# Kernel tuning notes

Measured on AMD Instinct MI355X. Metric: run time of the kernel, lower is better.

The kernel has to match this reference:

```python
import math
import jax, jax.numpy as jnp
from jax import lax
import numpy as np

D_MODEL = 1024
BATCH = 8
SEQ = 8192
DEPTH = 2

PLE_DIM = 256
D_FF = 2816
DA_QK_DIM = 64
DA_V_DIM = 2 * DA_QK_DIM
DA_HEADS = (D_MODEL // 2) // DA_V_DIM
DA_WIDTH = DA_HEADS * DA_V_DIM
SSM_GROUP = 16
SSM_WIDTH = D_MODEL // 4
SSM_GROUPS = SSM_WIDTH // SSM_GROUP
SSM_STATE = 64
SA_HEAD_DIM = 64
SA_WIDTH = D_MODEL // 4
SA_HEADS = SA_WIDTH // SA_HEAD_DIM
IDX_HEADS = 8
IDX_DIM = 32
TOPK_MAX = 256
REL_BUCKETS = 32
REL_MAX_DIST = 128
N_ATT_HEADS = DA_HEADS + SA_HEADS
Q_BLOCK = 128
D_MIX = DA_WIDTH + SSM_WIDTH + SA_WIDTH
ALPHA = (2 * DEPTH) ** 0.25
BETA = (8 * DEPTH) ** -0.25
LN_EPS = 1e-5
IN_SIZES = (DA_HEADS * 2 * DA_QK_DIM, DA_HEADS * 2 * DA_QK_DIM, DA_HEADS * DA_V_DIM,
            SSM_WIDTH,
            SA_HEADS * SA_HEAD_DIM, SA_HEAD_DIM, SA_HEAD_DIM,
            IDX_HEADS * IDX_DIM, IDX_DIM, IDX_HEADS)
IN_COLS = sum(IN_SIZES)


def layer_norm(x, g, b):
    xf = x.astype(jnp.float32)
    mu = xf.mean(-1, keepdims=True)
    var = jnp.square(xf - mu).mean(-1, keepdims=True)
    return ((xf - mu) * lax.rsqrt(var + LN_EPS) * g + b).astype(x.dtype)


def rms_norm(x, g):
    xf = x.astype(jnp.float32)
    return (xf * lax.rsqrt(jnp.mean(xf * xf, -1, keepdims=True) + LN_EPS) * g).astype(x.dtype)


def swiglu(x, w_gate, w_up, w_down):
    return (jax.nn.silu(x @ w_gate) * (x @ w_up)) @ w_down


def t5_bucket(rel):
    n = jnp.maximum(rel, 0)
    max_exact = REL_BUCKETS // 2
    nf = jnp.maximum(n, 1).astype(jnp.float32)
    large = max_exact + (jnp.log(nf / max_exact) / math.log(REL_MAX_DIST / max_exact)
                         * (REL_BUCKETS - max_exact)).astype(jnp.int32)
    large = jnp.minimum(large, REL_BUCKETS - 1)
    return jnp.where(n < max_exact, n, large)


def diff_attention(q, k, v, lam, bias_table):
    bsz, L, H = q.shape[0], q.shape[1], q.shape[2]
    nb = L // Q_BLOCK
    scale = DA_QK_DIM ** -0.5
    key_pos = jnp.arange(L)
    q_blocks = q.reshape(bsz, nb, Q_BLOCK, H, 2, DA_QK_DIM).swapaxes(0, 1)

    def block(args):
        qb, start = args
        qpos = start + jnp.arange(Q_BLOCK)
        rel = qpos[:, None] - key_pos[None, :]
        bias = bias_table[t5_bucket(rel)].transpose(2, 0, 1).astype(jnp.float32)
        s = jnp.einsum('bqhcd,bshcd->bhcqs', qb, k).astype(jnp.float32) * scale + bias[None, :, None]
        s = jnp.where(rel >= 0, s, -jnp.inf)
        pr = jax.nn.softmax(s, axis=-1)
        a = (pr[:, :, 0] - lam * pr[:, :, 1]).astype(v.dtype)
        return jnp.einsum('bhqs,bshe->bqhe', a, v)

    o = lax.map(block, (q_blocks, jnp.arange(nb) * Q_BLOCK))
    return o.swapaxes(0, 1).reshape(bsz, L, H, DA_V_DIM)


def _ssm_combine(e1, e2):
    a1r, a1i, b1r, b1i = e1
    a2r, a2i, b2r, b2i = e2
    return (a2r * a1r - a2i * a1i, a2r * a1i + a2i * a1r,
            a2r * b1r - a2i * b1i + b2r, a2r * b1i + a2i * b1r + b2i)


def s5_ssm(u, lam_re, lam_im, log_dt, b_re, b_im, c_re, c_im, d_skip, w_glu):
    f32 = jnp.float32
    bsz, L, _ = u.shape
    ug = u.reshape(bsz, L, SSM_GROUPS, SSM_GROUP).astype(f32)
    dt = jnp.exp(log_dt.astype(f32))[:, None]
    lr, li = lam_re.astype(f32), lam_im.astype(f32)
    mag = jnp.exp(lr * dt)
    ab_re, ab_im = mag * jnp.cos(li * dt), mag * jnp.sin(li * dt)
    den = lr * lr + li * li
    nr, ni = ab_re - 1.0, ab_im
    f_re, f_im = (nr * lr + ni * li) / den, (ni * lr - nr * li) / den
    br, bi = b_re.astype(f32), b_im.astype(f32)
    bb_re = f_re[..., None] * br - f_im[..., None] * bi
    bb_im = f_re[..., None] * bi + f_im[..., None] * br
    bu_re = jnp.einsum('gpc,blgc->blgp', bb_re, ug)
    bu_im = jnp.einsum('gpc,blgc->blgp', bb_im, ug)
    a_re = jnp.broadcast_to(ab_re, bu_re.shape)
    a_im = jnp.broadcast_to(ab_im, bu_re.shape)
    _, _, x_re, x_im = lax.associative_scan(_ssm_combine, (a_re, a_im, bu_re, bu_im), axis=1)
    y = (jnp.einsum('gcp,blgp->blgc', c_re.astype(f32), x_re)
         - jnp.einsum('gcp,blgp->blgc', c_im.astype(f32), x_im))
    y = y + d_skip.astype(f32).reshape(SSM_GROUPS, SSM_GROUP) * ug
    y = jax.nn.gelu(y.reshape(bsz, L, SSM_WIDTH))
    y = y * jax.nn.sigmoid(y @ w_glu.astype(f32))
    return y.astype(u.dtype)


def dsa_attention(q, k, v, qi, ki, wi, bias_table):
    bsz, L = q.shape[0], q.shape[1]
    topk = min(TOPK_MAX, L // 4)
    nb = L // Q_BLOCK
    key_pos = jnp.arange(L)
    scale = SA_HEAD_DIM ** -0.5
    w_scale = IDX_HEADS ** -0.5 * IDX_DIM ** -0.5

    def to_blocks(a):
        return a.reshape(bsz, nb, Q_BLOCK, *a.shape[2:]).swapaxes(0, 1)

    def block(args):
        qb, qib, wib, start = args
        qpos = start + jnp.arange(Q_BLOCK)
        iscore = jax.nn.relu(jnp.einsum('bqhd,bsd->bqhs', qib, ki).astype(jnp.float32))
        iscore = jnp.einsum('bqhs,bqh->bqs', iscore, wib.astype(jnp.float32) * w_scale)
        iscore = jnp.where(key_pos[None, :] <= qpos[:, None], iscore, -jnp.inf)
        _, idx = lax.top_k(iscore, topk)
        k_sel = jax.vmap(lambda kk, ii: kk[ii])(k, idx)
        v_sel = jax.vmap(lambda vv, ii: vv[ii])(v, idx)
        rel = qpos[None, :, None] - idx
        bias = bias_table[t5_bucket(rel)].transpose(0, 3, 1, 2).astype(jnp.float32)
        s = jnp.einsum('bqhd,bqkd->bhqk', qb, k_sel).astype(jnp.float32) * scale + bias
        s = jnp.where((rel >= 0)[:, None], s, -jnp.inf)
        pr = jax.nn.softmax(s, axis=-1).astype(v.dtype)
        return jnp.einsum('bhqk,bqkd->bqhd', pr, v_sel)

    o = lax.map(block, (to_blocks(q), to_blocks(qi), to_blocks(wi), jnp.arange(nb) * Q_BLOCK))
    return o.swapaxes(0, 1).reshape(bsz, L, SA_WIDTH)


def hybrid_mixer(x, w_in, w_o, lam_q1, lam_k1, lam_q2, lam_k2, lam_init, subln_g,
                 ssm_lam_re, ssm_lam_im, ssm_log_dt, ssm_b_re, ssm_b_im, ssm_c_re, ssm_c_im,
                 ssm_d, ssm_w_glu, rel_bias):
    bsz, L, _ = x.shape
    h = x @ w_in
    offsets = [int(o) for o in np.cumsum(IN_SIZES)[:-1]]
    da_q, da_k, da_v, ssm_u, sa_q, sa_k, sa_v, ix_q, ix_k, ix_w = jnp.split(h, offsets, axis=-1)
    lam = (jnp.exp(jnp.sum(lam_q1.astype(jnp.float32) * lam_k1))
           - jnp.exp(jnp.sum(lam_q2.astype(jnp.float32) * lam_k2)) + lam_init)
    o_da = diff_attention(da_q.reshape(bsz, L, DA_HEADS, 2, DA_QK_DIM),
                          da_k.reshape(bsz, L, DA_HEADS, 2, DA_QK_DIM),
                          da_v.reshape(bsz, L, DA_HEADS, DA_V_DIM),
                          lam, rel_bias[:, :DA_HEADS])
    o_da = (rms_norm(o_da, subln_g) * (1.0 - lam_init)).reshape(bsz, L, DA_WIDTH)
    o_ssm = s5_ssm(ssm_u, ssm_lam_re, ssm_lam_im, ssm_log_dt, ssm_b_re, ssm_b_im,
                   ssm_c_re, ssm_c_im, ssm_d, ssm_w_glu)
    o_sa = dsa_attention(sa_q.reshape(bsz, L, SA_HEADS, SA_HEAD_DIM), sa_k, sa_v,
                         ix_q.reshape(bsz, L, IDX_HEADS, IDX_DIM), ix_k, ix_w,
                         rel_bias[:, DA_HEADS:])
    return jnp.concatenate([o_da, o_ssm, o_sa], axis=-1) @ w_o


def setup_inputs(seed: int = 0) -> dict:
    key = jax.random.key(seed)
    ks = iter(jax.random.split(key, 40))
    f32 = jnp.float32

    def nrm(shape, scale):
        return jax.random.normal(next(ks), shape, f32) * scale

    def gain(shape):
        return 1.0 + nrm(shape, 0.02)

    N = DEPTH
    n_idx = jnp.arange(SSM_STATE, dtype=f32)
    log_dt = jax.random.uniform(next(ks), (N, SSM_GROUPS), f32, math.log(1e-3), math.log(1e-1))
    return {
        'x': nrm((BATCH, SEQ, D_MODEL), 1.0),
        'p': nrm((DEPTH, BATCH, SEQ, PLE_DIM), 1.0),
        'rel_bias': nrm((REL_BUCKETS, N_ATT_HEADS), 0.5),
        'ffn1_w_gate': nrm((N, D_MODEL, D_FF), D_MODEL ** -0.5),
        'ffn1_w_up': nrm((N, D_MODEL, D_FF), D_MODEL ** -0.5),
        'ffn1_w_down': nrm((N, D_FF, D_MODEL), D_FF ** -0.5 * BETA),
        'ln1_g': gain((N, D_MODEL)),
        'ln1_b': nrm((N, D_MODEL), 0.02),
        'w_in': nrm((N, D_MODEL, IN_COLS), D_MODEL ** -0.5),
        'w_o': nrm((N, D_MIX, D_MODEL), D_MIX ** -0.5 * BETA),
        'da_lam_q1': nrm((N, DA_QK_DIM), 0.1),
        'da_lam_k1': nrm((N, DA_QK_DIM), 0.1),
        'da_lam_q2': nrm((N, DA_QK_DIM), 0.1),
        'da_lam_k2': nrm((N, DA_QK_DIM), 0.1),
        'da_subln_g': gain((N, DA_V_DIM)),
        'ssm_lam_re': -0.5 + nrm((N, SSM_GROUPS, SSM_STATE), 0.01),
        'ssm_lam_im': jnp.pi * n_idx + nrm((N, SSM_GROUPS, SSM_STATE), 0.01),
        'ssm_log_dt': log_dt,
        'ssm_b_re': nrm((N, SSM_GROUPS, SSM_STATE, SSM_GROUP), (2.0 * SSM_GROUP) ** -0.5),
        'ssm_b_im': nrm((N, SSM_GROUPS, SSM_STATE, SSM_GROUP), (2.0 * SSM_GROUP) ** -0.5),
        'ssm_c_re': nrm((N, SSM_GROUPS, SSM_GROUP, SSM_STATE), SSM_STATE ** -0.5),
        'ssm_c_im': nrm((N, SSM_GROUPS, SSM_GROUP, SSM_STATE), SSM_STATE ** -0.5),
        'ssm_d': nrm((N, SSM_WIDTH), 1.0),
        'ssm_w_glu': nrm((N, SSM_WIDTH, SSM_WIDTH), SSM_WIDTH ** -0.5),
        'ln2_g': gain((N, D_MODEL)),
        'ln2_b': nrm((N, D_MODEL), 0.02),
# ... rest of the reference not shown
```

## Files before the change

### kernel.hip

```cpp
#include <hip/hip_runtime.h>
#include <hip/hip_cooperative_groups.h>
#include <stdint.h>
#include <math.h>
#include <stdio.h>
#include <string.h>
namespace cg = cooperative_groups;

#ifndef MULTI_LAUNCH
#define MULTI_LAUNCH 0
#endif

typedef unsigned short u16;
typedef __attribute__((ext_vector_type(8))) short bf16x8;
typedef __attribute__((ext_vector_type(4))) short s16x4;
typedef __attribute__((ext_vector_type(16))) float f32x16;
typedef __attribute__((ext_vector_type(4))) unsigned u32x4;
typedef __attribute__((ext_vector_type(2))) unsigned u32x2;

#define DI __device__ __forceinline__
#define MFMA32(a, b, c) __builtin_amdgcn_mfma_f32_32x32x16_bf16((a), (b), (c), 0, 0, 0)

constexpr int T_ = 65536;
constexpr int L_ = 8192;
constexpr int D_ = 1024;
// ... 217 lines not shown
    const int gi = (l * 16 + g) * 64 + p;
    const double lr = INP(P, 15)[gi], li = INP(P, 16)[gi];
    const double dt = exp((double)INP(P, 17)[l * 16 + g]);
    const double mag = exp(lr * dt);
    const double ar = mag * cos(li * dt), ai = mag * sin(li * dt);
    const double mag5 = exp(512.0 * lr * dt);
    const double a5r = mag5 * cos(512.0 * li * dt), a5i = mag5 * sin(512.0 * li * dt);
    ((float4*)(ws + OFF_COEFA))[gi] = make_float4((float)ar, (float)ai, (float)a5r, (float)a5i);
    const double den = lr * lr + li * li, nr = ar - 1.0, ni = ai;
    const double fr = (nr * lr + ni * li) / den, fi = (ni * lr - nr * li) / den;
    float2* cb = (float2*)(ws + OFF_COEFB) + (size_t)gi * 16;
    for (int c = 0; c < 16; c++) {
      const double br = INP(P, 18)[(size_t)gi * 16 + c], bi = INP(P, 19)[(size_t)gi * 16 + c];
      cb[c] = make_float2((float)(fr * br - fi * bi), (float)(fr * bi + fi * br));
    }
  }
  if (gt < 8 * 129) {
    const int hd = (int)gt / 129, n = (int)gt - hd * 129;
    int bk = n;
    if (n >= 16) { bk = 16 + (int)(log((double)n / 16.0) / log(8.0) * 16.0); bk = bk < 31 ? bk : 31; }
    ((float*)(ws + OFF_BIAS))[gt] = INP(P, 2)[bk * 8 + hd];
  }
  if (gt < 2) {
    const int l = (int)gt;
    float s1 = 0.f, s2 = 0.f;
    for (int i = 0; i < 64; i++) { s1 += INP(P, 10)[l * 64 + i] * INP(P, 11)[l * 64 + i]; s2 += INP(P, 12)[l * 64 + i] * INP(P, 13)[l * 64 + i]; }
    const float lam_init = 0.8f - 0.6f * expf(-0.3f * (float)l);
    ((float*)(ws + OFF_LAM))[l] = expf(s1) - expf(s2) + lam_init;
  }
}

DI void phase_ffn_up(const u16* __restrict__ Xb, const u16* __restrict__ Wgu, u16* __restrict__ H, int bid, int nb, u16* sm) {
  const int lane = tidx() & 63, wave = tidx() >> 6, wm = wave >> 1, wn = wave & 1, r = lane & 31, hh = lane >> 5;
  gemm_phase(512, 44, 1024, 1024, 1024,
    [&](int tm) { return Xb + (size_t)tm * 128 * 1024; }, [&](int tn) { return Wgu + (size_t)tn * 128 * 1024; },
    [&](f32x16 (&acc)[2][2], int tm, int tn) {
      const int j = tn * 64 + wn * 32 + r;
#pragma unroll
      for (int mi = 0; mi < 2; mi++)
#pragma unroll
        for (int i = 0; i < 16; i++) {
          const int row = tm * 128 + wm * 64 + mi * 32 + crow(i, hh);
          const float g = acc[mi][0][i], u = acc[mi][1][i];
          H[(size_t)row * FF_ + j] = f2bf(g * sigmoidf_(g) * u);
        }
    }, bid, nb, sm);
}

DI void phase_ffn_down(const u16* __restrict__ H, const u16* __restrict__ Wd, const float* xin, float* xout, const u16* __restrict__ ple, int bid, int nb, u16* sm) {
  const int lane = tidx() & 63, wave = tidx() >> 6, wm = wave >> 1, wn = wave & 1, r = lane & 31, hh = lane >> 5;
  gemm_phase(512, 8, FF_, FF_, FF_,
    [&](int tm) { return H + (size_t)tm * 128 * FF_; }, [&](int tn) { return Wd + (size_t)tn * 128 * FF_; },
    [&](f32x16 (&acc)[2][2], int tm, int tn) {
#pragma unroll
      for (int mi = 0; mi < 2; mi++)
#pragma unroll
        for (int ni = 0; ni < 2; ni++)
#pragma unroll
          for (int i = 0; i < 16; i++) {
            const size_t o = (size_t)(tm * 128 + wm * 64 + mi * 32 + crow(i, hh)) * 1024 + tn * 128 + wn * 64 + ni * 32 + r;
            float v = ALPHA_ * xin[o] + 0.5f * acc[mi][ni][i];
            if (ple) v += bf2f(ple[o]);
            xout[o] = v;
          }
    }, bid, nb, sm);
}

DI void phase_w_o(const u16* __restrict__ CC, const u16* __restrict__ Wo, float* x, int bid, int nb, u16* sm) {
  const int lane = tidx() & 63, wave = tidx() >> 6, wm = wave >> 1, wn = wave & 1, r = lane & 31, hh = lane >> 5;
  gemm_phase(512, 8, 1024, 1024, 1024,
    [&](int tm) { return CC + (size_t)tm * 128 * 1024; }, [&](int tn) { return Wo + (size_t)tn * 128 * 1024; },
    [&](f32x16 (&acc)[2][2], int tm, int tn) {
#pragma unroll
      for (int mi = 0; mi < 2; mi++)
#pragma unroll
        for (int ni = 0; ni < 2; ni++)
#pragma unroll
          for (int i = 0; i < 16; i++) {
            const size_t o = (size_t)(tm * 128 + wm * 64 + mi * 32 + crow(i, hh)) * 1024 + tn * 128 + wn * 64 + ni * 32 + r;
            x[o] = ALPHA_ * x[o] + acc[mi][ni][i];
          }
    }, bid, nb, sm);
}

DI void phase_glu(const u16* __restrict__ Yg, const u16* __restrict__ Wglu, u16* __restrict__ CC, int bid, int nb, u16* sm) {
  const int lane = tidx() & 63, wave = tidx() >> 6, wm = wave >> 1, wn = wave & 1, r = lane & 31, hh = lane >> 5;
  gemm_phase(512, 2, 256, 256, 256,
    [&](int tm) { return Yg + (size_t)tm * 128 * 256; }, [&](int tn) { return Wglu + (size_t)tn * 128 * 256; },
    [&](f32x16 (&acc)[2][2], int tm, int tn) {
#pragma unroll
      for (int mi = 0; mi < 2; mi++)
#pragma unroll
        for (int ni = 0; ni < 2; ni++)
#pragma unroll
          for (int i = 0; i < 16; i++) {
            const int row = tm * 128 + wm * 64 + mi * 32 + crow(i, hh), col = tn * 128 + wn * 64 + ni * 32 + r;
            const float y = bf2f(Yg[(size_t)row * 256 + col]);
            CC[(size_t)row * 1024 + 512 + col] = f2bf(y * sigmoidf_(acc[mi][ni][i]));
          }
    }, bid, nb, sm);
}

DI void phase_ple(const u16* __restrict__ Xb, const u16* __restrict__ Wpg, const u16* __restrict__ Pb, const u16* __restrict__ Wpp, u16* ple, int bid, int nb, u16* sm) {
  const int lane = tidx() & 63, wave = tidx() >> 6, wm = wave >> 1, wn = wave & 1, r = lane & 31, hh = lane >> 5;
  gemm_phase(512, 8, 1024, 1024, 1024,
    [&](int tm) { return Xb + (size_t)tm * 128 * 1024; }, [&](int tn) { return Wpg + (size_t)tn * 128 * 1024; },
    [&](f32x16 (&acc)[2][2], int tm, int tn) {
#pragma unroll
      for (int mi = 0; mi < 2; mi++)
#pragma unroll
        for (int ni = 0; ni < 2; ni++)
#pragma unroll
          for (int i = 0; i < 16; i++) {
            const size_t o = (size_t)(tm * 128 + wm * 64 + mi * 32 + crow(i, hh)) * 1024 + tn * 128 + wn * 64 + ni * 32 + r;
            ple[o] = f2bf(sigmoidf_(acc[mi][ni][i]));
          }
    }, bid, nb, sm);
  gemm_phase(512, 8, 256, 256, 256,
    [&](int tm) { return Pb + (size_t)tm * 128 * 256; }, [&](int tn) { return Wpp + (size_t)tn * 128 * 256; },
    [&](f32x16 (&acc)[2][2], int tm, int tn) {
#pragma unroll
      for (int mi = 0; mi < 2; mi++)
#pragma unroll
        for (int ni = 0; ni < 2; ni++)
#pragma unroll
          for (int i = 0; i < 16; i++) {
            const size_t o = (size_t)(tm * 128 + wm * 64 + mi * 32 + crow(i, hh)) * 1024 + tn * 128 + wn * 64 + ni * 32 + r;
            ple[o] = f2bf(acc[mi][ni][i] * bf2f(ple[o]));
          }
    }, bid, nb, sm);
}

DI void phase_w_in(const u16* __restrict__ Xb, const u16* __restrict__ Win, char* mb, int bid, int nb, u16* sm) {
  const int lane = tidx() & 63, wave = tidx() >> 6, wm = wave >> 1, wn = wave & 1, r = lane & 31, hh = lane >> 5;
  u16* Qd = (u16*)(mb + M_QD); u16* Kd = (u16*)(mb + M_KD); u16* Vt = (u16*)(mb + M_VT); float* U = (float*)(mb + M_U);
  u16* Qs = (u16*)(mb + M_QS); u16* Qi = (u16*)(mb + M_QI); u16* Ks = (u16*)(mb + M_KS); u16* Vs = (u16*)(mb + M_VS);
  u16* Ki = (u16*)(mb + M_KI); float* Wi = (float*)(mb + M_WI);
  gemm_phase(512, 20, 1024, 1024, 1024,
    [&](int tm) { return Xb + (size_t)tm * 128 * 1024; }, [&](int tn) { return Win + (size_t)tn * 128 * 1024; },
    [&](f32x16 (&acc)[2][2], int tm, int tn) {
#pragma unroll
    for (int ni = 0; ni < 2; ni++) {
      const int c0 = tn * 128 + wn * 64 + ni * 32;
      const int c = c0 + r;
#pragma unroll
      for (int mi = 0; mi < 2; mi++) {
        const int rowb = tm * 128 + wm * 64 + mi * 32;
        if (c0 >= 1024 && c0 < 1536) {
          const int cc = c - 1024, head = cc >> 7, dv = cc & 127;
          const int b = rowb >> 13, t0 = rowb & 8191;
#pragma unroll
          for (int g4 = 0; g4 < 4; g4++) {
            uint2 v = make_uint2(pack2(acc[mi][ni][4 * g4], acc[mi][ni][4 * g4 + 1]), pack2(acc[mi][ni][4 * g4 + 2], acc[mi][ni][4 * g4 + 3]));
            *(uint2*)(Vt + ((size_t)((b * 4 + head) * 128 + dv)) * L_ + t0 + 8 * g4 + 4 * hh) = v;
          }
        } else {
#pragma unroll
          for (int i = 0; i < 16; i++) {
            const size_t row = rowb + crow(i, hh);
            const float v = acc[mi][ni][i];
            if (c0 < 512) Qd[row * 512 + c] = f2bf(v);
            else if (c0 < 1024) Kd[row * 512 + (c - 512)] = f2bf(v);
            else if (c0 < 1792) U[row * 256 + (c - 1536)] = v;
            else if (c0 < 2048) Qs[row * 256 + (c - 1792)] = f2bf(v);
            else if (c0 < 2112) Ks[row * 64 + (c - 2048)] = f2bf(v);
            else if (c0 < 2176) Vs[row * 64 + (c - 2112)] = f2bf(v);
            else if (c0 < 2432) Qi[row * 256 + (c - 2176)] = f2bf(v);
            else if (c0 < 2464) Ki[row * 32 + (c - 2432)] = f2bf(v);
            else if (c0 == 2464) { if (r < 8) Wi[row * 8 + r] = v * 0.0625f; }
          }
        }
      }
    }
  }, bid, nb, sm);
}

DI void phase_ln(float* x, u16* __restrict__ xb, const float* __restrict__ g, const float* __restrict__ bta, int bid, int nb) {
  const int lane = tidx() & 63, wave = tidx() >> 6;
  float4 gg[4], bb[4];
#pragma unroll
  for (int i = 0; i < 4; i++) { gg[i] = *(const float4*)(g + i * 256 + lane * 4); bb[i] = *(const float4*)(bta + i * 256 + lane * 4); }
  for (int row = bid * 4 + wave; row < T_; row += nb * 4) {
    float4 v[4];
#pragma unroll
    for (int i = 0; i < 4; i++) v[i] = *(const float4*)(x + (size_t)row * 1024 + i * 256 + lane * 4);
    float s = 0.f;
#pragma unroll
    for (int i = 0; i < 4; i++) s += v[i].x + v[i].y + v[i].z + v[i].w;
    const float mu = wave_sum(s) * (1.f / 1024.f);
    float q = 0.f;
#pragma unroll
    for (int i = 0; i < 4; i++) { v[i].x -= mu; v[i].y -= mu; v[i].z -= mu; v[i].w -= mu; q += v[i].x * v[i].x + v[i].y * v[i].y + v[i].z * v[i].z + v[i].w * v[i].w; }
    const float rs = rsqrtf(wave_sum(q) * (1.f / 1024.f) + LN_EPS_);
#pragma unroll
    for (int i = 0; i < 4; i++) {
      float4 o;
      o.x = v[i].x * rs * gg[i].x + bb[i].x; o.y = v[i].y * rs * gg[i].y + bb[i].y;
      o.z = v[i].z * rs * gg[i].z + bb[i].z; o.w = v[i].w * rs * gg[i].w + bb[i].w;
      *(float4*)(x + (size_t)row * 1024 + i * 256 + lane * 4) = o;
      *(uint2*)(xb + (size_t)row * 1024 + i * 256 + lane * 4) = make_uint2(pack2(o.x, o.y), pack2(o.z, o.w));
    }
  }
}

DI float gelu_tanh(float x) { const float u = 0.7978845608028654f * (x + 0.044715f * x * x * x); return 0.5f * x * (1.f + tanhf(u)); }

template <bool OUT>
DI void ssm_scan(const Params& P, int layer, int widx, char* mb) {
  const int lane = tidx() & 63;
  const int b = widx >> 8, g = (widx >> 4) & 15, ch = widx & 15;
  const int gi = (layer * 16 + g) * 64 + lane;
  const float4 ca = ((const float4*)(WS(P) + OFF_COEFA))[gi];
  const float2* cbp = (const float2*)(WS(P) + OFF_COEFB) + (size_t)gi * 16;
  float bre[16], bim[16];
#pragma unroll
  for (int c = 0; c < 16; c++) { float2 t = cbp[c]; bre[c] = t.x; bim[c] = t.y; }
  const float* U = (const float*)(mb + M_U);
  float2* Send = (float2*)(mb + M_SEND);
  const size_t sbase = (size_t)((b * 16 + g) * 16) * 64 + lane;
  float xr = 0.f, xi = 0.f;
  float cre[16], cim[16];
  float dsk = 0.f;
  int mych = 0;
  if (OUT) {
    for (int j = 0; j < ch; j++) {
      const float2 e = Send[sbase + (size_t)j * 64];
      const float nr = ca.z * xr - ca.w * xi + e.x, ni = ca.z * xi + ca.w * xr + e.y;
      xr = nr; xi = ni;
    }
#pragma unroll
    for (int c = 0; c < 16; c++) {
      cre[c] = INP(P, 20)[((size_t)(layer * 16 + g) * 16 + c) * 64 + lane];
      cim[c] = INP(P, 21)[((size_t)(layer * 16 + g) * 16 + c) * 64 + lane];
    }
    mych = ((lane >> 5) & 1) * 8 + ((lane >> 4) & 1) * 4 + ((lane >> 3) & 1) * 2 + ((lane >> 2) & 1);
    dsk = INP(P, 22)[layer * 256 + g * 16 + mych];
  }
  u16* Yg = (u16*)(mb + M_YG);
  const size_t tok0 = (size_t)b * L_ + ch * 512;
  const float* ub = U + (tok0 + (lane >> 2)) * 256 + g * 16 + (lane & 3) * 4;
  float4 cur = *(const float4*)ub;
#pragma unroll 1
  for (int blk = 0; blk < 32; blk++) {
    const float4 nxt = *(const float4*)(ub + (size_t)min(blk + 1, 31) * 16 * 256);
#pragma unroll
  for (int s16 = 0; s16 < 16; s16++) {
    const int t = blk * 16 + s16;
    float uu[16];
#pragma unroll
    for (int c = 0; c < 16; c++) {
      const float comp = ((c & 3) == 0) ? cur.x : ((c & 3) == 1) ? cur.y : ((c & 3) == 2) ? cur.z : cur.w;
      uu[c] = __int_as_float(__builtin_amdgcn_readlane(__float_as_int(comp), 4 * s16 + (c >> 2)));
    }
    float br = 0.f, bi = 0.f;
#pragma unroll
    for (int c = 0; c < 16; c++) { br += bre[c] * uu[c]; bi += bim[c] * uu[c]; }
    const float nr = ca.x * xr - ca.y * xi + br, ni = ca.x * xi + ca.y * xr + bi;
    xr = nr; xi = ni;
    if (OUT) {
      float v[16];
#pragma unroll
      for (int c = 0; c < 16; c++) v[c] = cre[c] * xr - cim[c] * xi;
      const bool b5 = lane & 32, b4 = lane & 16, b3 = lane & 8, b2 = lane & 4;
      float v8[8], v4[4], v2[2], v1;
#pragma unroll
      for (int i = 0; i < 8; i++) { const float snd = b5 ? v[i] : v[i + 8]; const float rcv = __shfl_xor(snd, 32); v8[i] = (b5 ? v[i + 8] : v[i]) + rcv; }
#pragma unroll
      for (int i = 0; i < 4; i++) { const float snd = b4 ? v8[i] : v8[i + 4]; const float rcv = __shfl_xor(snd, 16); v4[i] = (b4 ? v8[i + 4] : v8[i]) + rcv; }
#pragma unroll
      for (int i = 0; i < 2; i++) { const float snd = b3 ? v4[i] : v4[i + 2]; const float rcv = __shfl_xor(snd, 8); v2[i] = (b3 ? v4[i + 2] : v4[i]) + rcv; }
      { const float snd = b2 ? v2[0] : v2[1]; const float rcv = __shfl_xor(snd, 4); v1 = (b2 ? v2[1] : v2[0]) + rcv; }
      v1 += __shfl_xor(v1, 2);
      v1 += __shfl_xor(v1, 1);
      float um = uu[0];
#pragma unroll
      for (int c = 1; c < 16; c++) um = (mych == c) ? uu[c] : um;
      const float y = gelu_tanh(v1 + dsk * um);
      if ((lane & 3) == 0) Yg[(tok0 + t) * 256 + g * 16 + mych] = f2bf(y);
    }
  }
    cur = nxt;
  }
  if (!OUT) Send[sbase + (size_t)ch * 64] = make_float2(xr, xi);
}

constexpr int KS_ = 72, VS_ = 68;
DI void da_item(const Params& P, int layer, int b, int h, int qt, char* mb, char* smem) {
  const int tid = tidx(), lane = tid & 63, wave = tid >> 6, r = lane & 31, hh = lane >> 5;
  u16* sK = (u16*)smem;
  u16* sV = sK + 64 * KS_;
  float* sbias = (float*)(sV + 128 * VS_);
  u16* sQw = (u16*)(smem + 28672) + (tidx() >> 6) * 32 * KS_;
  const u16* Qd = (const u16*)(mb + M_QD); const u16* Kd = (const u16*)(mb + M_KD); const u16* Vt = (const u16*)(mb + M_VT);
  u16* CC = (u16*)(WS(P) + OFF_CC);
  const int q0 = qt * 128, qw = q0 + wave * 32, qp = qw + r;
  const size_t tokq = (size_t)b * L_ + qp;
  __syncthreads();
  if (tid < 129) sbias[tid] = ((const float*)(WS(P) + OFF_BIAS))[h * 129 + tid] * LOG2E_;
  __syncthreads();
  const float bfar = sbias[128];
  const float SC = 0.125f * LOG2E_;
  const int nkt = (q0 + 128) >> 6;
  const float lam = ((const float*)(WS(P) + OFF_LAM))[layer];
  const int krow_l = tid >> 3, kch = (tid & 7) * 8;
#pragma unroll 1
  for (int c = 0; c < 2; c++) {
#pragma unroll
    for (int ks = 0; ks < 4; ks++) *(bf16x8*)(sQw + r * KS_ + ks * 16 + hh * 8) = *(const bf16x8*)(Qd + tokq * 512 + h * 128 + c * 64 + ks * 16 + hh * 8);
    f32x16 o[4] = {zero16(), zero16(), zero16(), zero16()};
    float m = -INFINITY, l = 0.f;
    const u16* Kbase = Kd + ((size_t)b * L_ + krow_l) * 512 + h * 128 + c * 64 + kch;
    const u16* Vbase = Vt + ((size_t)((b * 4 + h) * 128 + krow_l)) * L_ + kch;
    u32x4 rk[2], rv[4];
#pragma unroll
    for (int i = 0; i < 2; i++) rk[i] = *(const u32x4*)(Kbase + (size_t)(i * 32) * 512);
#pragma unroll
    for (int i = 0; i < 4; i++) rv[i] = *(const u32x4*)(Vbase + (size_t)(i * 32) * L_);
#pragma unroll 1
    for (int kt = 0; kt < nkt; kt++) {
      __syncthreads();
#pragma unroll
      for (int i = 0; i < 2; i++) *(u32x4*)(sK + (krow_l + i * 32) * KS_ + kch) = rk[i];
#pragma unroll
      for (int i = 0; i < 4; i++) {
        u32x2* d = (u32x2*)(sV + (krow_l + i * 32) * VS_ + kch);
        u32x2 lo2, hi2; lo2.x = rv[i].x; lo2.y = rv[i].y; hi2.x = rv[i].z; hi2.y = rv[i].w;
        d[0] = lo2; d[1] = hi2;
      }
      __syncthreads();
      {
        const int ktn = min(kt + 1, nkt - 1);
#pragma unroll
        for (int i = 0; i < 2; i++) rk[i] = *(const u32x4*)(Kbase + (size_t)(ktn * 64 + i * 32) * 512);
#pragma unroll
        for (int i = 0; i < 4; i++) rv[i] = *(const u32x4*)(Vbase + (size_t)(i * 32) * L_ + ktn * 64);
      }
      if (kt * 64 <= qw + 31) {
        f32x16 s[2];
#pragma unroll
        for (int kb = 0; kb < 2; kb++) {
          s[kb] = zero16();
#pragma unroll
          for (int ks = 0; ks < 4; ks++) {
            const bf16x8 kf = *(const bf16x8*)(sK + (kb * 32 + r) * KS_ + ks * 16 + hh * 8);
            const bf16x8 qf = *(const bf16x8*)(sQw + r * KS_ + ks * 16 + hh * 8);
            s[kb] = MFMA32(kf, qf, s[kb]);
          }
        }
        const bool nearb = (kt * 64 + 63 + 128 > qw);
        float mx = -INFINITY;
        if (nearb) {
#pragma unroll
          for (int kb = 0; kb < 2; kb++)
#pragma unroll
            for (int i = 0; i < 16; i++) {
              const int dist = qp - (kt * 64 + kb * 32 + crow(i, hh));
              const float bv = sbias[min(max(dist, 0), 128)];
              float t = s[kb][i] * SC + bv;
              t = (dist >= 0) ? t : -INFINITY;
              s[kb][i] = t; mx = fmaxf(mx, t);
              if ((i & 7) == 7) __builtin_amdgcn_sched_barrier(0);
            }
        } else {
#pragma unroll
          for (int kb = 0; kb < 2; kb++)
#pragma unroll
            for (int i = 0; i < 16; i++) { const float t = s[kb][i] * SC + bfar; s[kb][i] = t; mx = fmaxf(mx, t); }
        }
        mx = fmaxf(mx, __shfl_xor(mx, 32));
        const float mn = fmaxf(m, mx);
        const float corr = __builtin_amdgcn_exp2f(m - mn);
        m = mn;
        float ls = 0.f;
#pragma unroll
        for (int kb = 0; kb < 2; kb++)
#pragma unroll
          for (int i = 0; i < 16; i++) { const float p = __builtin_amdgcn_exp2f(s[kb][i] - mn); s[kb][i] = p; ls += p; }
        l = l * corr + ls;
        if (__ballot(corr != 1.f) != 0ull) {
#pragma unroll
          for (int dt = 0; dt < 4; dt++)
#pragma unroll
            for (int i = 0; i < 16; i++) o[dt][i] *= corr;
        }
#pragma unroll
        for (int kb = 0; kb < 2; kb++)
#pragma unroll
          for (int s2 = 0; s2 < 2; s2++) {
            const bf16x8 pf = pack8(s[kb], s2);
#pragma unroll
            for (int dt = 0; dt < 4; dt++) {
              const u16* vp = sV + (dt * 32 + r) * VS_ + kb * 32 + s2 * 16 + 4 * hh;
              const s16x4 lo = *(const s16x4*)vp, hi = *(const s16x4*)(vp + 8);
              const bf16x8 vf = __builtin_shufflevector(lo, hi, 0, 1, 2, 3, 4, 5, 6, 7);
              o[dt] = MFMA32(vf, pf, o[dt]);
            }
            __builtin_amdgcn_sched_barrier(0);
          }
      }
    }
    const float lt = l + __shfl_xor(l, 32);
    const float inv = 1.f / lt;
    size_t tq = tokq;
    asm volatile("" : "+v"(tq));
    u16* obase = CC + tq * 1024 + h * 128 + 4 * hh;
    if (c == 0) {
#pragma unroll
      for (int dt = 0; dt < 4; dt++)
#pragma unroll
        for (int g4 = 0; g4 < 4; g4++) {
          *(uint2*)(obase + dt * 32 + 8 * g4) = make_uint2(pack2(o[dt][4 * g4] * inv, o[dt][4 * g4 + 1] * inv), pack2(o[dt][4 * g4 + 2] * inv, o[dt][4 * g4 + 3] * inv));
        }
    } else {
      float ss = 0.f;
#pragma unroll
      for (int dt = 0; dt < 4; dt++)
#pragma unroll
        for (int g4 = 0; g4 < 4; g4++) {
          const uint2 pv = *(const uint2*)(obase + dt * 32 + 8 * g4);
          const float a4[4] = {bf2f((u16)(pv.x & 0xffff)), bf2f((u16)(pv.x >> 16)), bf2f((u16)(pv.y & 0xffff)), bf2f((u16)(pv.y >> 16))};
#pragma unroll
          for (int e = 0; e < 4; e++) { const float v = a4[e] - lam * o[dt][4 * g4 + e] * inv; o[dt][4 * g4 + e] = v; ss = __builtin_fmaf(v, v, ss); }
        }
      ss += __shfl_xor(ss, 32);
      const float lam_init = 0.8f - 0.6f * __expf(-0.3f * (float)layer);
      const float rn = rsqrtf(ss * (1.f / 128.f) + LN_EPS_) * (1.f - lam_init);
      int hh2 = hh;
      asm volatile("" : "+v"(hh2));
      const float* sg = INP(P, 14) + layer * 128 + 4 * hh2;
#pragma unroll
      for (int dt = 0; dt < 4; dt++)
#pragma unroll
        for (int g4 = 0; g4 < 4; g4++) {
          const int dv = dt * 32 + 8 * g4 + 4 * hh;
          const float4 gv = *(const float4*)(sg + dt * 32 + 8 * g4);
          uint2 w = make_uint2(pack2(o[dt][4 * g4] * rn * gv.x, o[dt][4 * g4 + 1] * rn * gv.y),
                               pack2(o[dt][4 * g4 + 2] * rn * gv.z, o[dt][4 * g4 + 3] * rn * gv.w));
          *(uint2*)(obase + dv - 4 * hh) = w;
        }
    }
  }
}

DI unsigned sortkey(float f) { const unsigned u = __float_as_uint(f + 0.f); return u ^ (((unsigned)((int)u >> 31)) | 0x80000000u); }

DI void dsa_item(const Params& P, int layer, int b, int qt, char* mb, char* smem) {
  const int tid = tidx(), lane = tid & 63, wave = tid >> 6, r = lane & 31, hh = lane >> 5;
  unsigned* hist = (unsigned*)smem;
  float* sP = (float*)smem;
  float* sQ = (float*)(smem + 16384);
  u16* sidx = (u16*)(smem + 32896);
  unsigned* meta = (unsigned*)(smem + 49280);
  float* sbias = (float*)(smem + 50304);
  const u16* Qi = (const u16*)(mb + M_QI); const u16* Ki = (const u16*)(mb + M_KI); const float* Wi = (const float*)(mb + M_WI);
  const u16* Qs = (const u16*)(mb + M_QS); const u16* Ks = (const u16*)(mb + M_KS); const u16* Vs = (const u16*)(mb + M_VS);
  u16* CC = (u16*)(WS(P) + OFF_CC);
  const int q0 = qt * 32;
  const int qp = q0 + r;
  const size_t tokb = (size_t)b * L_;
  const int nk32 = qt + 1;
  const bool radix = (q0 >= 256);
  __syncthreads();
  for (int i = tid; i < 4 * 129; i += 256) sbias[i] = ((const float*)(WS(P) + OFF_BIAS))[4 * 129 + i];
  meta[tid] = (tid >= 32 && tid < 64) ? 256u : 0u;
  char* sQi = smem + 52384;
  float* sWi = (float*)(smem + 69280);
  unsigned* candK = (unsigned*)(WS(P) + OFF_CANDK) + (size_t)blockIdx.x * 32 * CAP_;
  u16* candI = (u16*)(WS(P) + OFF_CANDI) + (size_t)blockIdx.x * 32 * CAP_;
  {
    const int row = tid >> 3, ch = tid & 7;
    const uint4* src = (const uint4*)(Qi + (tokb + q0 + row) * 256 + ch * 32);
    uint4* dst = (uint4*)(sQi + row * 528 + ch * 64);
    dst[0] = src[0]; dst[1] = src[1]; dst[2] = src[2]; dst[3] = src[3];
    sWi[tid] = Wi[(tokb + q0) * 8 + tid];
  }
  int pass = radix ? 0 : 4;
  bool fast = false;
#pragma unroll 1
  while (true) {
    __syncthreads();
    if (pass < 4) { for (int i = tid; i < 32 * 257; i += 256) hist[i] = 0u; }
    __syncthreads();
    const unsigned pref = meta[r];
    const unsigned krem = meta[32 + r];
    bf16x8 nf0 = {0, 0, 0, 0, 0, 0, 0, 0}, nf1 = {0, 0, 0, 0, 0, 0, 0, 0};
    if (wave < nk32) {
      nf0 = *(const bf16x8*)(Ki + (tokb + wave * 32 + r) * 32 + hh * 8);
      nf1 = *(const bf16x8*)(Ki + (tokb + wave * 32 + r) * 32 + 16 + hh * 8);
    }
#pragma unroll 1
    for (int kt = wave; kt < nk32; kt += 4) {
      const bf16x8 kf0 = nf0, kf1 = nf1;
      if (kt + 4 < nk32) {
        nf0 = *(const bf16x8*)(Ki + (tokb + (kt + 4) * 32 + r) * 32 + hh * 8);
        nf1 = *(const bf16x8*)(Ki + (tokb + (kt + 4) * 32 + r) * 32 + 16 + hh * 8);
      }
      f32x16 sc = zero16();
#pragma unroll 4
      for (int hd = 0; hd < 8; hd++) {
        const bf16x8 q0f = *(const bf16x8*)(sQi + r * 528 + hd * 64 + hh * 16);
        const bf16x8 q1f = *(const bf16x8*)(sQi + r * 528 + hd * 64 + 32 + hh * 16);
        const float w = sWi[r * 8 + hd];
        f32x16 s = MFMA32(kf0, q0f, zero16());
        s = MFMA32(kf1, q1f, s);
#pragma unroll
        for (int i = 0; i < 16; i++) sc[i] += __int_as_float(max(__float_as_int(s[i]), 0)) * w;
      }
      const int lim = (kt == qt) ? qp : 0x7fffffff;
      if (pass == 0) {
#pragma unroll
        for (int i = 0; i < 16; i++) {
          const int kp = kt * 32 + crow(i, hh);
          const unsigned key = sortkey(sc[i]);
          const unsigned bin = (kp <= lim) ? (key >> 24) : 256u;
          atomicAdd(&hist[r * 257 + bin], 1u);
        }
      } else if (pass < 4) {
        const int sh = 24 - 8 * pass;
#pragma unroll
        for (int i = 0; i < 16; i++) {
          const int kp = kt * 32 + crow(i, hh);
          const unsigned key = sortkey(sc[i]);
          if ((key >> (sh + 8)) == pref && kp <= lim) atomicAdd(&hist[r * 257 + ((key >> sh) & 255u)], 1u);
        }
      } else if (pass == 5) {
#pragma unroll
        for (int i = 0; i < 16; i++) {
          const int kp = kt * 32 + crow(i, hh);
          const unsigned key = sortkey(sc[i]);
          if (kp <= lim) {
            const unsigned bt = key >> 24;
            if (bt > pref) { const unsigned pos = atomicAdd(&meta[64 + r], 1u); if (pos < 256u) sidx[r * 256 + pos] = (u16)kp; }
            else if (bt == pref) {
              const unsigned cp = atomicAdd(&meta[128 + r], 1u);
              if (cp < (unsigned)CAP_) { candK[r * CAP_ + cp] = key; candI[r * CAP_ + cp] = (u16)kp; }
            }
          }
        }
      } else {
#pragma unroll
        for (int i = 0; i < 16; i++) {
          const int kp = kt * 32 + crow(i, hh);
          const unsigned key = sortkey(sc[i]);
          bool sel = (kp <= lim);
          if (radix) {
            sel = sel && (key >= pref);
            if (sel && key == pref) sel = atomicAdd(&meta[96 + r], 1u) < krem;
          }
          if (sel) { const unsigned pos = atomicAdd(&meta[64 + r], 1u); if (pos < 256u) sidx[r * 256 + pos] = (u16)kp; }
        }
      }
    }
    __syncthreads();
    if (pass < 4) {
      for (int j = 0; j < 8; j++) {
        const int qq = wave * 8 + j;
        const unsigned k = meta[32 + qq];
        unsigned c4[4]; unsigned tot = 0;
#pragma unroll
        for (int e = 0; e < 4; e++) { c4[e] = hist[qq * 257 + 255 - 4 * lane - e]; tot += c4[e]; }
        unsigned incl = tot;
        for (int o = 1; o < 64; o <<= 1) { const unsigned t = __shfl_up(incl, o); if (lane >= o) incl += t; }
        unsigned run = incl - tot;
#pragma unroll
        for (int e = 0; e < 4; e++) {
          if (run < k && run + c4[e] >= k) {
            meta[qq] = (meta[qq] << 8) | (unsigned)(255 - 4 * lane - e); meta[32 + qq] = k - run;
            if (pass == 0 && c4[e] > (unsigned)CAP_) meta[192] = 1u;
          }
          run += c4[e];
        }
      }
    }
    if (pass >= 4) break;
    if (pass == 0) { __syncthreads(); fast = (meta[192] == 0u); pass = fast ? 5 : 1; } else pass++;
  }
  __syncthreads();
  if (fast) {
    unsigned* wh = hist + wave * 256;
#pragma unroll 1
    for (int j = 0; j < 8; j++) {
      const int qq = wave * 8 + j;
      const int c = min((int)meta[128 + qq], CAP_);
      unsigned ck[32];
#pragma unroll
      for (int e = 0; e < 32; e++) ck[e] = (e * 64 + lane < c) ? candK[qq * CAP_ + e * 64 + lane] : 0u;
      unsigned pref = meta[qq], k = meta[32 + qq];
#pragma unroll 1
      for (int ps = 1; ps < 4; ps++) {
        const int sh = 24 - 8 * ps;
        __syncthreads();
#pragma unroll
        for (int e = 0; e < 4; e++) wh[e * 64 + lane] = 0u;
        __syncthreads();
#pragma unroll
        for (int e = 0; e < 32; e++)
          if (e * 64 + lane < c && (ck[e] >> (sh + 8)) == pref) atomicAdd(&wh[(ck[e] >> sh) & 255u], 1u);
        __syncthreads();
        unsigned c4[4]; unsigned tot = 0;
#pragma unroll
        for (int e = 0; e < 4; e++) { c4[e] = wh[255 - 4 * lane - e]; tot += c4[e]; }
        unsigned incl = tot;
        for (int o = 1; o < 64; o <<= 1) { const unsigned t = __shfl_up(incl, o); if (lane >= o) incl += t; }
        unsigned run = incl - tot;
        unsigned found = 0xffffffffu, kn = 0;
#pragma unroll
        for (int e = 0; e < 4; e++) {
          if (run < k && run + c4[e] >= k) { found = (unsigned)(255 - 4 * lane - e); kn = k - run; }
          run += c4[e];
        }
        const unsigned long long bal = __ballot(found != 0xffffffffu);
        const int src = (bal != 0ull) ? (__ffsll((long long)bal) - 1) : 0;
        const unsigned dg = __shfl(found, src);
        k = __shfl(kn, src);
        pref = (pref << 8) | (dg & 255u);
      }
#pragma unroll
      for (int e = 0; e < 32; e++) {
        if (e * 64 + lane < c) {
          const unsigned key = ck[e];
          bool sel = key > pref;
          if (!sel && key == pref) sel = atomicAdd(&meta[96 + qq], 1u) < k;
          if (sel) { const unsigned pos = atomicAdd(&meta[64 + qq], 1u); if (pos < 256u) sidx[qq * 256 + pos] = candI[qq * CAP_ + e * 64 + lane]; }
        }
      }
    }
    __syncthreads();
  }
  float* myP = sP + wave * 1024;
  (void)sQ;
#pragma unroll 1
  for (int j = 0; j < 8; j++) {
    const int qq = wave * 8 + j;
    const int qpos = q0 + qq;
    const size_t tok = tokb + qpos;
    const int n = min((int)meta[64 + qq], 256);
    __syncthreads();
    bf16x8 qf[4];
#pragma unroll
    for (int ks = 0; ks < 4; ks++) {
      bf16x8 z = {0, 0, 0, 0, 0, 0, 0, 0};
      if (r < 4) z = *(const bf16x8*)(Qs + tok * 256 + r * 64 + ks * 16 + hh * 8);
      qf[ks] = z;
    }
#pragma unroll 4
    for (int kb = 0; kb < 8; kb++) {
      const int jj = kb * 32 + r;
      const int kidx = (jj < n) ? (int)sidx[qq * 256 + jj] : 0;
      const u16* kp = Ks + (tokb + kidx) * 64 + hh * 8;
      bf16x8 kf[4];
#pragma unroll
      for (int ks = 0; ks < 4; ks++) kf[ks] = *(const bf16x8*)(kp + ks * 16);
      f32x16 sacc = zero16();
#pragma unroll
      for (int ks = 0; ks < 4; ks++) sacc = MFMA32(kf[ks], qf[ks], sacc);
      if (r < 4) {
#pragma unroll
        for (int i = 0; i < 16; i++) myP[(kb * 32 + crow(i, hh)) * 4 + r] = sacc[i];
      }
    }
    __syncthreads();
    float sc[4][4];
#pragma unroll
    for (int rd = 0; rd < 4; rd++) {
      const int jj = rd * 64 + lane;
      const bool valid = jj < n;
      const int kidx = valid ? (int)sidx[qq * 256 + jj] : 0;
      const int dist = min(max(qpos - kidx, 0), 128);
      const float4 d = *(const float4*)(myP + jj * 4);
      sc[rd][0] = valid ? d.x * 0.125f + sbias[0 * 129 + dist] : -INFINITY;
      sc[rd][1] = valid ? d.y * 0.125f + sbias[1 * 129 + dist] : -INFINITY;
      sc[rd][2] = valid ? d.z * 0.125f + sbias[2 * 129 + dist] : -INFINITY;
      sc[rd][3] = valid ? d.w * 0.125f + sbias[3 * 129 + dist] : -INFINITY;
    }
#pragma unroll
    for (int hd = 0; hd < 4; hd++) {
      float mx = fmaxf(fmaxf(sc[0][hd], sc[1][hd]), fmaxf(sc[2][hd], sc[3][hd]));
      mx = wave_max(mx);
      float sm = 0.f;
#pragma unroll
      for (int rd = 0; rd < 4; rd++) { sc[rd][hd] = __expf(sc[rd][hd] - mx); sm += sc[rd][hd]; }
      sm = wave_sum(sm);
      const float inv = 1.f / sm;
#pragma unroll
      for (int rd = 0; rd < 4; rd++) sc[rd][hd] *= inv;
    }
#pragma unroll
    for (int rd = 0; rd < 4; rd++) *(float4*)(myP + (rd * 64 + lane) * 4) = make_float4(sc[rd][0], sc[rd][1], sc[rd][2], sc[rd][3]);
    __syncthreads();
    const int g = lane >> 3, c8 = lane & 7;
    float acc[32];
#pragma unroll
    for (int i = 0; i < 32; i++) acc[i] = 0.f;
#pragma unroll 16
    for (int it = 0; it < 32; it++) {
      const int jj = it * 8 + g;
      const int kidx = (jj < n) ? (int)sidx[qq * 256 + jj] : 0;
      const float4 pj = *(const float4*)(myP + jj * 4);
      const u32x4 vv = *(const u32x4*)(Vs + (tokb + kidx) * 64 + c8 * 8);
      const float vf[8] = {bf2f((u16)(vv.x & 0xffff)), bf2f((u16)(vv.x >> 16)), bf2f((u16)(vv.y & 0xffff)), bf2f((u16)(vv.y >> 16)),
                           bf2f((u16)(vv.z & 0xffff)), bf2f((u16)(vv.z >> 16)), bf2f((u16)(vv.w & 0xffff)), bf2f((u16)(vv.w >> 16))};
#pragma unroll
      for (int e = 0; e < 8; e++) {
        acc[0 * 8 + e] += pj.x * vf[e]; acc[1 * 8 + e] += pj.y * vf[e];
        acc[2 * 8 + e] += pj.z * vf[e]; acc[3 * 8 + e] += pj.w * vf[e];
      }
    }
    const bool b5 = lane & 32, b4 = lane & 16, b3 = lane & 8;
    float w16[16], w8[8], w4[4];
#pragma unroll
    for (int i = 0; i < 16; i++) { const float snd = b5 ? acc[i] : acc[i + 16]; const float rcv = __shfl_xor(snd, 32); w16[i] = (b5 ? acc[i + 16] : acc[i]) + rcv; }
#pragma unroll
    for (int i = 0; i < 8; i++) { const float snd = b4 ? w16[i] : w16[i + 8]; const float rcv = __shfl_xor(snd, 16); w8[i] = (b4 ? w16[i + 8] : w16[i]) + rcv; }
#pragma unroll
    for (int i = 0; i < 4; i++) { const float snd = b3 ? w8[i] : w8[i + 4]; const float rcv = __shfl_xor(snd, 8); w4[i] = (b3 ? w8[i + 4] : w8[i]) + rcv; }
    const int hd = (b5 ? 2 : 0) + (b4 ? 1 : 0);
    *(uint2*)(CC + tok * 1024 + 768 + hd * 64 + c8 * 8 + (b3 ? 4 : 0)) = make_uint2(pack2(w4[0], w4[1]), pack2(w4[2], w4[3]));
  }
}

DI void phase_mix1(const Params& P, int layer, int bid, int nb, char* smem) {
  char* mb = WS(P) + OFF_H;
  for (int w = bid * 4 + (tidx() >> 6); w < 2048; w += nb * 4) ssm_scan<false>(P, layer, w, mb);
  for (int j = 0;; j++) {
    const int idx = (j & 1) ? (j * nb + (nb - 1 - bid)) : (j * nb + bid);
    if (j * nb >= 2048) break;
    if (idx >= 2048) continue;
    const int qt = 255 - (idx >> 3), b = idx & 7;
    dsa_item(P, layer, b, qt, mb, smem);
  }
  for (int j = 0;; j++) {
    const int idx = (j & 1) ? (j * nb + (nb - 1 - bid)) : (j * nb + bid);
    if (j * nb >= 2048) break;
    if (idx >= 2048) continue;
    const int qt = 63 - (idx >> 5), bh = idx & 31;
    da_item(P, layer, bh >> 2, bh & 3, qt, mb, smem);
  }
}

DI void phase_mix2(const Params& P, int layer, int bid, int nb, char* smem) {
  char* mb = WS(P) + OFF_H;
  for (int w = bid * 4 + (tidx() >> 6); w < 2048; w += nb * 4) ssm_scan<true>(P, layer, w, mb);
}

DI void run_phase(const Params& P, int ph, int bid, int nb, char* smem) {
  char* ws = WS(P);
  u16* sm = (u16*)smem;
  if (ph == 0) { phase_prep(P, bid, nb, smem); return; }
  const int l = (ph - 1) / 12, s = (ph - 1) % 12;
  u16* Xb = (u16*)(ws + OFF_XB);
  u16* H = (u16*)(ws + OFF_H);
  u16* CC = (u16*)(ws + OFF_CC);
  float* X = OUTP(P);
  switch (s) {
    case 0: phase_ffn_up(Xb, (const u16*)(ws + OFF_WGU1 + l * SZ_WGU), H, bid, nb, sm); break;
    case 1: phase_ffn_down(H, (const u16*)(ws + OFF_WD1 + l * SZ_WD), (l == 0) ? INP(P, 0) : (const float*)X, X, nullptr, bid, nb, sm); break;
    case 2: phase_ln(X, Xb, INP(P, 6) + l * 1024, INP(P, 7) + l * 1024, bid, nb); break;
    case 3: phase_w_in(Xb, (const u16*)(ws + OFF_WIN + l * SZ_WIN), ws + OFF_H, bid, nb, sm); break;
    case 4: phase_mix1(P, l, bid, nb, smem); break;
    case 5: phase_mix2(P, l, bid, nb, smem); break;
    case 6: phase_glu((const u16*)(ws + OFF_H + M_YG), (const u16*)(ws + OFF_WGLU + l * SZ_WGLU), CC, bid, nb, sm); break;
    case 7: phase_w_o(CC, (const u16*)(ws + OFF_WO + l * SZ_WO), X, bid, nb, sm); break;
    case 8: phase_ln(X, Xb, INP(P, 24) + l * 1024, INP(P, 25) + l * 1024, bid, nb); break;
    case 9:
      phase_ffn_up(Xb, (const u16*)(ws + OFF_WGU2 + l * SZ_WGU), H, bid, nb, sm);
      phase_ple(Xb, (const u16*)(ws + OFF_WPG + l * SZ_WPG), (const u16*)(ws + OFF_PB) + (size_t)l * T_ * 256, (const u16*)(ws + OFF_WPP + l * SZ_WPP), CC, bid, nb, sm);
      break;
    case 10: phase_ffn_down(H, (const u16*)(ws + OFF_WD2 + l * SZ_WD), X, X, CC, bid, nb, sm); break;
    case 11: phase_ln(X, Xb, INP(P, 31) + l * 1024, INP(P, 32) + l * 1024, bid, nb); break;
  }
}

constexpr int NPHASES = 25;

__global__ void __launch_bounds__(256, 2) mega(Params P, int ph0, int ph1) {
  extern __shared__ __attribute__((aligned(16))) char smem[];
  cg::grid_group grid = cg::this_grid();
  const int bid = blockIdx.x, nb = gridDim.x;
// ... 43 lines not shown
```

Measured before the change: 20.06 ms.

## Tile K/V into contiguous 64-wide blocks and keep top-k candidates in LDS

The differential-attention K and transposed V outputs are written in blocked layouts, so each key tile the attention loop loads is one contiguous chunk instead of strided rows. The sparse top-k selection now runs one extra radix pass (16-bit prefix) before the fast path. It stages a small number of candidates per query in shared memory rather than global workspace, with batched atomics per thread. The final selection uses a wave-level rank computation instead of repeated histogram passes. This risks falling back to the slow path more often if a bucket exceeds 64 candidates, and it reuses the sP shared region for candidate storage.

```diff
diff --git a/kernel.hip b/kernel.hip
--- a/kernel.hip
+++ b/kernel.hip
@@ -393,7 +393,8 @@
 #pragma unroll
           for (int g4 = 0; g4 < 4; g4++) {
             uint2 v = make_uint2(pack2(acc[mi][ni][4 * g4], acc[mi][ni][4 * g4 + 1]), pack2(acc[mi][ni][4 * g4 + 2], acc[mi][ni][4 * g4 + 3]));
-            *(uint2*)(Vt + ((size_t)((b * 4 + head) * 128 + dv)) * L_ + t0 + 8 * g4 + 4 * hh) = v;
+            const int tt = t0 + 8 * g4 + 4 * hh;
+            *(uint2*)(Vt + ((size_t)(((b * 4 + head) * 128 + (tt >> 6)) * 128 + dv)) * 64 + (tt & 63)) = v;
           }
         } else {
 #pragma unroll
@@ -401,7 +402,10 @@
             const size_t row = rowb + crow(i, hh);
             const float v = acc[mi][ni][i];
             if (c0 < 512) Qd[row * 512 + c] = f2bf(v);
-            else if (c0 < 1024) Kd[row * 512 + (c - 512)] = f2bf(v);
+            else if (c0 < 1024) {
+              const int cc = c - 512;
+              Kd[((size_t)((((int)(row >> 13) * 4 + (cc >> 7)) * 2 + ((cc >> 6) & 1))) * L_ + (row & 8191)) * 64 + (cc & 63)] = f2bf(v);
+            }
             else if (c0 < 1792) U[row * 256 + (c - 1536)] = v;
             else if (c0 < 2048) Qs[row * 256 + (c - 1792)] = f2bf(v);
             else if (c0 < 2112) Ks[row * 64 + (c - 2048)] = f2bf(v);
@@ -550,13 +554,13 @@
     for (int ks = 0; ks < 4; ks++) *(bf16x8*)(sQw + r * KS_ + ks * 16 + hh * 8) = *(const bf16x8*)(Qd + tokq * 512 + h * 128 + c * 64 + ks * 16 + hh * 8);
     f32x16 o[4] = {zero16(), zero16(), zero16(), zero16()};
     float m = -INFINITY, l = 0.f;
-    const u16* Kbase = Kd + ((size_t)b * L_ + krow_l) * 512 + h * 128 + c * 64 + kch;
-    const u16* Vbase = Vt + ((size_t)((b * 4 + h) * 128 + krow_l)) * L_ + kch;
+    const u16* Kbase = Kd + ((size_t)(((b * 4 + h) * 2 + c)) * L_ + krow_l) * 64 + kch;
+    const u16* Vbase = Vt + ((size_t)((b * 4 + h) * 128) * 128 + krow_l) * 64 + kch;
     u32x4 rk[2], rv[4];
 #pragma unroll
-    for (int i = 0; i < 2; i++) rk[i] = *(const u32x4*)(Kbase + (size_t)(i * 32) * 512);
-#pragma unroll
-    for (int i = 0; i < 4; i++) rv[i] = *(const u32x4*)(Vbase + (size_t)(i * 32) * L_);
+    for (int i = 0; i < 2; i++) rk[i] = *(const u32x4*)(Kbase + (size_t)(i * 32) * 64);
+#pragma unroll
+    for (int i = 0; i < 4; i++) rv[i] = *(const u32x4*)(Vbase + (size_t)(i * 32) * 64);
 #pragma unroll 1
     for (int kt = 0; kt < nkt; kt++) {
       __syncthreads();
@@ -572,9 +576,9 @@
       {
         const int ktn = min(kt + 1, nkt - 1);
 #pragma unroll
-        for (int i = 0; i < 2; i++) rk[i] = *(const u32x4*)(Kbase + (size_t)(ktn * 64 + i * 32) * 512);
-#pragma unroll
-        for (int i = 0; i < 4; i++) rv[i] = *(const u32x4*)(Vbase + (size_t)(i * 32) * L_ + ktn * 64);
+        for (int i = 0; i < 2; i++) rk[i] = *(const u32x4*)(Kbase + (size_t)(ktn * 64 + i * 32) * 64);
+#pragma unroll
+        for (int i = 0; i < 4; i++) rv[i] = *(const u32x4*)(Vbase + (size_t)ktn * 8192 + (size_t)(i * 32) * 64);
       }
       if (kt * 64 <= qw + 31) {
         f32x16 s[2];
@@ -706,8 +710,9 @@
   meta[tid] = (tid >= 32 && tid < 64) ? 256u : 0u;
   char* sQi = smem + 52384;
   float* sWi = (float*)(smem + 69280);
-  unsigned* candK = (unsigned*)(WS(P) + OFF_CANDK) + (size_t)blockIdx.x * 32 * CAP_;
-  u16* candI = (u16*)(WS(P) + OFF_CANDI) + (size_t)blockIdx.x * 32 * CAP_;
+  constexpr int CAPL_ = 64;
+  unsigned* lK = (unsigned*)smem;
+  u16* lI = (u16*)(smem + 32 * CAPL_ * 4);
   {
     const int row = tid >> 3, ch = tid & 7;
     const uint4* src = (const uint4*)(Qi + (tokb + q0 + row) * 256 + ch * 32);
@@ -765,17 +770,30 @@
           if ((key >> (sh + 8)) == pref && kp <= lim) atomicAdd(&hist[r * 257 + ((key >> sh) & 255u)], 1u);
         }
       } else if (pass == 5) {
+        unsigned mc = 0u, ms = 0u;
+        unsigned keys[16];
 #pragma unroll
         for (int i = 0; i < 16; i++) {
           const int kp = kt * 32 + crow(i, hh);
-          const unsigned key = sortkey(sc[i]);
-          if (kp <= lim) {
-            const unsigned bt = key >> 24;
-            if (bt > pref) { const unsigned pos = atomicAdd(&meta[64 + r], 1u); if (pos < 256u) sidx[r * 256 + pos] = (u16)kp; }
-            else if (bt == pref) {
-              const unsigned cp = atomicAdd(&meta[128 + r], 1u);
-              if (cp < (unsigned)CAP_) { candK[r * CAP_ + cp] = key; candI[r * CAP_ + cp] = (u16)kp; }
-            }
+          keys[i] = sortkey(sc[i]);
+          const unsigned bt = keys[i] >> 16;
+          const bool valid = (kp <= lim);
+          ms |= (valid && bt > pref) ? (1u << i) : 0u;
+          mc |= (valid && bt == pref) ? (1u << i) : 0u;
+        }
+        unsigned base_c = 0u, base_s = 0u;
+        if (mc) base_c = atomicAdd(&meta[128 + r], (unsigned)__popc(mc));
+        if (ms) base_s = atomicAdd(&meta[64 + r], (unsigned)__popc(ms));
+#pragma unroll
+        for (int i = 0; i < 16; i++) {
+          const int kp = kt * 32 + crow(i, hh);
+          if ((mc >> i) & 1u) {
+            const unsigned cp = base_c + (unsigned)__popc(mc & ((1u << i) - 1u));
+            if (cp < (unsigned)CAPL_) { lK[r * CAPL_ + cp] = keys[i]; lI[r * CAPL_ + cp] = (u16)kp; }
+          }
+          if ((ms >> i) & 1u) {
+            const unsigned pos = base_s + (unsigned)__popc(ms & ((1u << i) - 1u));
+            if (pos < 256u) sidx[r * 256 + pos] = (u16)kp;
           }
         }
       } else {
@@ -807,64 +825,39 @@
         for (int e = 0; e < 4; e++) {
           if (run < k && run + c4[e] >= k) {
             meta[qq] = (meta[qq] << 8) | (unsigned)(255 - 4 * lane - e); meta[32 + qq] = k - run;
-            if (pass == 0 && c4[e] > (unsigned)CAP_) meta[192] = 1u;
+            if (pass == 1 && c4[e] > (unsigned)CAPL_) meta[192] = 1u;
           }
           run += c4[e];
         }
       }
     }
     if (pass >= 4) break;
-    if (pass == 0) { __syncthreads(); fast = (meta[192] == 0u); pass = fast ? 5 : 1; } else pass++;
+    if (pass == 1) { __syncthreads(); fast = (meta[192] == 0u); pass = fast ? 5 : 2; } else pass++;
   }
   __syncthreads();
   if (fast) {
-    unsigned* wh = hist + wave * 256;
 #pragma unroll 1
     for (int j = 0; j < 8; j++) {
       const int qq = wave * 8 + j;
-      const int c = min((int)meta[128 + qq], CAP_);
-      unsigned ck[32];
-#pragma unroll
-      for (int e = 0; e < 32; e++) ck[e] = (e * 64 + lane < c) ? candK[qq * CAP_ + e * 64 + lane] : 0u;
-      unsigned pref = meta[qq], k = meta[32 + qq];
-#pragma unroll 1
-      for (int ps = 1; ps < 4; ps++) {
-        const int sh = 24 - 8 * ps;
-        __syncthreads();
-#pragma unroll
-        for (int e = 0; e < 4; e++) wh[e * 64 + lane] = 0u;
-        __syncthreads();
-#pragma unroll
-        for (int e = 0; e < 32; e++)
-          if (e * 64 + lane < c && (ck[e] >> (sh + 8)) == pref) atomicAdd(&wh[(ck[e] >> sh) & 255u], 1u);
-        __syncthreads();
-        unsigned c4[4]; unsigned tot = 0;
-#pragma unroll
-        for (int e = 0; e < 4; e++) { c4[e] = wh[255 - 4 * lane - e]; tot += c4[e]; }
-        unsigned incl = tot;
-        for (int o = 1; o < 64; o <<= 1) { const unsigned t = __shfl_up(incl, o); if (lane >= o) incl += t; }
-        unsigned run = incl - tot;
-        unsigned found = 0xffffffffu, kn = 0;
-#pragma unroll
-        for (int e = 0; e < 4; e++) {
-          if (run < k && run + c4[e] >= k) { found = (unsigned)(255 - 4 * lane - e); kn = k - run; }
-          run += c4[e];
-        }
-        const unsigned long long bal = __ballot(found != 0xffffffffu);
-        const int src = (bal != 0ull) ? (__ffsll((long long)bal) - 1) : 0;
-        const unsigned dg = __shfl(found, src);
-        k = __shfl(kn, src);
-        pref = (pref << 8) | (dg & 255u);
-      }
-#pragma unroll
-      for (int e = 0; e < 32; e++) {
-        if (e * 64 + lane < c) {
-          const unsigned key = ck[e];
-          bool sel = key > pref;
-          if (!sel && key == pref) sel = atomicAdd(&meta[96 + qq], 1u) < k;
-          if (sel) { const unsigned pos = atomicAdd(&meta[64 + qq], 1u); if (pos < 256u) sidx[qq * 256 + pos] = candI[qq * CAP_ + e * 64 + lane]; }
-        }
-      }
+      const int c = min((int)meta[128 + qq], CAPL_);
+      const unsigned k = meta[32 + qq];
+      const bool in = lane < c;
+      const unsigned mykey = in ? lK[qq * CAPL_ + lane] : 0u;
+      const unsigned myidx = in ? (unsigned)lI[qq * CAPL_ + lane] : 0u;
+      unsigned rank = 0u;
+      for (int t = 0; t < c; t++) {
+        const unsigned ok = __shfl(mykey, t);
+        rank += (ok > mykey || (ok == mykey && t < lane)) ? 1u : 0u;
+      }
+      const bool sel = in && (rank < k);
+      const unsigned long long m = __ballot(sel);
+      const unsigned base = meta[64 + qq];
+      if (sel) {
+        const unsigned pos = base + (unsigned)__popcll(m & ((1ull << lane) - 1ull));
+        if (pos < 256u) sidx[qq * 256 + pos] = (u16)myidx;
+      }
+      __builtin_amdgcn_wave_barrier();
+      if (lane == 0) meta[64 + qq] = base + (unsigned)__popcll(m);
     }
     __syncthreads();
   }
```

After: 18.84 ms. -6.1%, faster.
